# Performance work log

Hardware: AMD Instinct MI355X
Metric: run time of the kernel (lower is better)

Reference implementation:

```python
import jax
import jax.numpy as jnp
from jax import lax
import numpy as np

D_MODEL = 1024
BATCH = 4
SEQ = 8192
DEPTH = 4

CTX_LEN = 256
GRID_W = 64
HEAD_DIM = 64
NA_HEADS = 8
NA_WIDTH = NA_HEADS * HEAD_DIM
NA_KH = 8
NA_KW = 16
LRU_WIDTH = D_MODEL // 2
LRU_BLOCKS = 8
LRU_BLOCK_DIM = LRU_WIDTH // LRU_BLOCKS
LRU_C = 8.0
CONV_W = 4
SWA_Q_HEADS = 8
SWA_KV_HEADS = 2
SWA_Q_WIDTH = SWA_Q_HEADS * HEAD_DIM
SWA_KV_WIDTH = SWA_KV_HEADS * HEAD_DIM
SWA_WINDOW = 128
SWA_BLOCK = 128
ROPE_BASE = 10000.0
D_FF = 4 * D_MODEL
NORM_EPS = 1e-6
MASK_VALUE = -1e30
IN_SIZES = (NA_WIDTH, NA_WIDTH, NA_WIDTH, LRU_WIDTH, LRU_WIDTH, SWA_Q_WIDTH, SWA_KV_WIDTH, SWA_KV_WIDTH, D_MODEL, D_MODEL, D_MODEL)
IN_SPLITS = tuple(sum(IN_SIZES[:i + 1]) for i in range(len(IN_SIZES) - 1))
IN_WIDTH = sum(IN_SIZES)
BRANCH_SIZES = (NA_WIDTH, LRU_WIDTH, SWA_Q_WIDTH)
BRANCH_SPLITS = (NA_WIDTH, NA_WIDTH + LRU_WIDTH)
MIX_WIDTH = sum(BRANCH_SIZES)


def rms_norm(x, g):
    xf = x.astype(jnp.float32)
    y = xf * lax.rsqrt(jnp.mean(xf * xf, axis=-1, keepdims=True) + NORM_EPS)
    return (y * g.astype(jnp.float32)).astype(x.dtype)


def modulate(h, shift, scale):
    return h * (1 + scale) + shift


def heads(t, n):
    return t.reshape(*t.shape[:-1], n, HEAD_DIM)


def axial_rope(n_tokens):
    t = jnp.arange(n_tokens, dtype=jnp.int32)
    row = (t // GRID_W).astype(jnp.float32)
    col = (t % GRID_W).astype(jnp.float32)
    n_freq = HEAD_DIM // 4
    inv_freq = ROPE_BASE ** (-jnp.arange(n_freq, dtype=jnp.float32) / n_freq)
    ang = jnp.concatenate([row[:, None] * inv_freq, col[:, None] * inv_freq], axis=-1)
    return jnp.cos(ang), jnp.sin(ang)


def apply_rope(t, cos, sin):
    tf = t.astype(jnp.float32)
    half = HEAD_DIM // 2
    t1, t2 = tf[..., :half], tf[..., half:]
    cs, sn = cos[None, :, None, :], sin[None, :, None, :]
    return jnp.concatenate([t1 * cs - t2 * sn, t2 * cs + t1 * sn], axis=-1).astype(t.dtype)


def context_attention(q, k, v, sink):
    B, T, H, d = q.shape
    G = k.shape[2]
    R = H // G
    qg = q.reshape(B, T, G, R, d)
    s = jnp.einsum('btgrd,bsgd->bgrts', qg, k, preferred_element_type=jnp.float32) * (d ** -0.5)
    if sink is not None:
        sk = jnp.broadcast_to(sink.astype(jnp.float32).reshape(1, G, R, 1, 1), (B, G, R, T, 1))
        s = jnp.concatenate([s, sk], axis=-1)
    p = jax.nn.softmax(s, axis=-1)
    if sink is not None:
        p = p[..., :-1]
    o = jnp.einsum('bgrts,bsgd->btgrd', p.astype(v.dtype), v)
    return o.reshape(B, T, H, d)


def neighbourhood_attention(q, k, v, kc, vc, rpb):
    B, S, H, d = q.shape
    rows = S // GRID_W
    kh = min(NA_KH, rows)
    kw = NA_KW
    scale = d ** -0.5
    qg = q.reshape(B, rows, GRID_W, H, d)
    kg = k.reshape(B, rows, GRID_W, H, d)
    vg = v.reshape(B, rows, GRID_W, H, d)
    col = np.arange(GRID_W)
    col_start = np.clip(col - kw // 2, 0, GRID_W - kw)
    col_idx = col_start[:, None] + np.arange(kw)[None, :]
    dc = col_idx - col[:, None] + (NA_KW - 1)
    rpb_c = rpb[:, :, dc]

    def one_row(r):
        rs = jnp.clip(r - kh // 2, 0, rows - kh)
        kn = lax.dynamic_slice_in_dim(kg, rs, kh, axis=1)[:, :, col_idx]
        vn = lax.dynamic_slice_in_dim(vg, rs, kh, axis=1)[:, :, col_idx]
        qr = lax.dynamic_index_in_dim(qg, r, axis=1, keepdims=False)
        s_loc = jnp.einsum('bwhd,biwjhd->bhwij', qr, kn, preferred_element_type=jnp.float32) * scale
        dr = rs + jnp.arange(kh) - r + (NA_KH - 1)
        bias = jnp.take(rpb_c, dr, axis=1).transpose(0, 2, 1, 3)
        s_loc = s_loc + bias.astype(jnp.float32)[None]
        s_ctx = jnp.einsum('bwhd,bchd->bhwc', qr, kc, preferred_element_type=jnp.float32) * scale
        logits = jnp.concatenate([s_loc.reshape(B, H, GRID_W, kh * kw), s_ctx], axis=-1)
        p = jax.nn.softmax(logits, axis=-1)
        p_loc = p[..., :kh * kw].reshape(B, H, GRID_W, kh, kw).astype(v.dtype)
        p_ctx = p[..., kh * kw:].astype(v.dtype)
        return (jnp.einsum('bhwij,biwjhd->bwhd', p_loc, vn)
                + jnp.einsum('bhwc,bchd->bwhd', p_ctx, vc))

    out = lax.map(one_row, jnp.arange(rows))
    return out.transpose(1, 0, 2, 3, 4).reshape(B, S, H, d)


def sliding_window_attention(q, k, v, kc, vc, sink):
    B, S, H, d = q.shape
    G = k.shape[2]
    R = H // G
    blk = SWA_BLOCK
    nb = S // blk
    qb = q.reshape(B, nb, blk, G, R, d)

    def band(t):
        tp = jnp.pad(t, ((0, 0), (blk, blk), (0, 0), (0, 0))).reshape(B, nb + 2, blk, G, d)
        return jnp.concatenate([tp[:, :-2], tp[:, 1:-1], tp[:, 2:]], axis=2)

    kb, vb = band(k), band(v)
    qpos = np.arange(blk)[:, None]
    kpos = np.arange(3 * blk)[None, :] - blk
    kabs = np.arange(nb)[:, None] * blk + kpos
    valid = ((np.abs(kpos - qpos) <= SWA_WINDOW)[None]
             & ((kabs >= 0) & (kabs < S))[:, None, :])
    scale = d ** -0.5
    s_loc = jnp.einsum('bnqgrd,bnkgd->bngrqk', qb, kb, preferred_element_type=jnp.float32) * scale
    s_loc = jnp.where(valid[None, :, None, None], s_loc, MASK_VALUE)
    s_ctx = jnp.einsum('bnqgrd,bcgd->bngrqc', qb, kc, preferred_element_type=jnp.float32) * scale
    sk = jnp.broadcast_to(sink.astype(jnp.float32).reshape(1, 1, G, R, 1, 1), (B, nb, G, R, blk, 1))
    p = jax.nn.softmax(jnp.concatenate([s_loc, s_ctx, sk], axis=-1), axis=-1)
    n_loc = 3 * blk
    p_loc = p[..., :n_loc].astype(v.dtype)
    p_ctx = p[..., n_loc:-1].astype(v.dtype)
    o = (jnp.einsum('bngrqk,bnkgd->bnqgrd', p_loc, vb)
         + jnp.einsum('bngrqc,bcgd->bnqgrd', p_ctx, vc))
    return o.reshape(B, S, H, d)


def centred_dwconv(x, w, b):
    T = x.shape[1]
    left = CONV_W // 2
    right = CONV_W - 1 - left
    xp = jnp.pad(x, ((0, 0), (left, right), (0, 0)))
    y = xp[:, 0:T] * w[0]
    for i in range(1, CONV_W):
        y = y + xp[:, i:i + T] * w[i]
    return y + b


def block_diag_linear(x, w, b):
    xb = x.reshape(*x.shape[:-1], LRU_BLOCKS, LRU_BLOCK_DIM)
    y = jnp.einsum('...nc,ncd->...nd', xb, w)
    return y.reshape(x.shape) + b


def rglru_coeffs(u, w_a, b_a, w_x, b_x, lam):
    r = jax.nn.sigmoid(block_diag_linear(u, w_a, b_a).astype(jnp.float32))
    i = jax.nn.sigmoid(block_diag_linear(u, w_x, b_x).astype(jnp.float32))
    log_a = -LRU_C * r * jax.nn.softplus(-lam.astype(jnp.float32))
    a = jnp.exp(log_a)
    mult = jnp.sqrt(-jnp.expm1(2.0 * log_a))
    return a, mult * i * u.astype(jnp.float32)


def linear_scan(a, b, h0, reverse):
    if reverse:
        a, b = jnp.flip(a, axis=1), jnp.flip(b, axis=1)
    b = b.at[:, 0].add(a[:, 0] * h0)

    def combine(l, r):
        return l[0] * r[0], r[0] * l[1] + r[1]

    _, h = lax.associative_scan(combine, (a, b), axis=1)
    return jnp.flip(h, axis=1) if reverse else h


def rg_lru_bidirectional(u_lat, u_ctx, w_a, b_a, w_x, b_x, lam):
    B, _, C = u_lat.shape
    y_lat = jnp.zeros(u_lat.shape, jnp.float32)
    y_ctx = jnp.zeros(u_ctx.shape, jnp.float32)
    for d in range(2):
        rev = d == 1
        a_c, b_c = rglru_coeffs(u_ctx, w_a[d], b_a[d], w_x[d], b_x[d], lam[d])
        h_c = linear_scan(a_c, b_c, jnp.zeros((B, C), jnp.float32), rev)
        h_c_final = h_c[:, 0] if rev else h_c[:, -1]
        a_l, b_l = rglru_coeffs(u_lat, w_a[d], b_a[d], w_x[d], b_x[d], lam[d])
        h_l = linear_scan(a_l, b_l, h_c_final, rev)
        y_lat = y_lat + h_l
        y_ctx = y_ctx + h_c
    return y_lat, y_ctx


def merge_branches(ys, gates, w_branch, w_out):
    w_parts = jnp.split(w_branch, BRANCH_SPLITS, axis=0)
    m = jax.nn.sigmoid(gates[0]) * (ys[0] @ w_parts[0])
    for y, g, w in zip(ys[1:], gates[1:], w_parts[1:]):
        m = m + jax.nn.sigmoid(g) * (y @ w)
    return m @ w_out


def sq_relu_mlp(h, w1, w2):
    return jnp.square(jax.nn.relu(h @ w1)) @ w2


def setup_inputs(seed: int = 0) -> dict:
    key = jax.random.key(seed)
    ks = jax.random.split(key, 24)
    f32 = jnp.float32
    L = DEPTH

    def nrm(k, shape, s):
        return s * jax.random.normal(k, shape, f32)

    u = jax.random.uniform(ks[16], (L, 2, LRU_WIDTH), f32, 0.9, 0.999)
    a0 = u ** (1.0 / LRU_C)
    lru_lambda = jnp.log(a0) - jnp.log1p(-a0)
    return {
        'x': nrm(ks[0], (BATCH, SEQ, D_MODEL), 1.0),
        'c': nrm(ks[1], (BATCH, D_MODEL), 1.0),
        'ctx': nrm(ks[2], (BATCH, CTX_LEN, D_MODEL), 1.0),
        'c_ctx': nrm(ks[3], (D_MODEL,), 1.0),
        'w_mod': nrm(ks[4], (L, D_MODEL, 6 * D_MODEL), 0.5 * D_MODEL ** -0.5),
        'b_mod': nrm(ks[5], (L, 6 * D_MODEL), 0.02),
        'norm1_g': 1.0 + nrm(ks[6], (L, D_MODEL), 0.05),
        'norm2_g': 1.0 + nrm(ks[7], (L, D_MODEL), 0.05),
        'w_in': nrm(ks[8], (L, D_MODEL, IN_WIDTH), D_MODEL ** -0.5),
        'na_rpb': nrm(ks[9], (L, NA_HEADS, 2 * NA_KH - 1, 2 * NA_KW - 1), 0.1),
        'conv_w': nrm(ks[10], (L, CONV_W, LRU_WIDTH), CONV_W ** -0.5),
        'conv_b': nrm(ks[11], (L, LRU_WIDTH), 0.01),
        'lru_wa': nrm(ks[12], (L, 2, LRU_BLOCKS, LRU_BLOCK_DIM, LRU_BLOCK_DIM), LRU_BLOCK_DIM ** -0.5),
        'lru_ba': nrm(ks[13], (L, 2, LRU_WIDTH), 0.01),
        'lru_wx': nrm(ks[14], (L, 2, LRU_BLOCKS, LRU_BLOCK_DIM, LRU_BLOCK_DIM), LRU_BLOCK_DIM ** -0.5),
        'lru_bx': nrm(ks[15], (L, 2, LRU_WIDTH), 0.01),
        'lru_lambda': lru_lambda,
        'swa_sink': nrm(ks[17], (L, SWA_Q_HEADS), 0.5),
        'w_branch': nrm(ks[18], (L, MIX_WIDTH, D_MODEL), NA_WIDTH ** -0.5),
        'w_out': nrm(ks[19], (L, D_MODEL, D_MODEL), D_MODEL ** -0.5),
        'w_ff1': nrm(ks[20], (L, D_MODEL, D_FF), D_MODEL ** -0.5),
        'w_ff2': nrm(ks[21], (L, D_FF, D_MODEL), D_FF ** -0.5),
        'final_g': 1.0 + nrm(ks[22], (D_MODEL,), 0.05),
    }


def reference(x, c, ctx, c_ctx, w_mod, b_mod, norm1_g, norm2_g, w_in, na_rpb, conv_w, conv_b,
              lru_wa, lru_ba, lru_wx, lru_bx, lru_lambda, swa_sink, w_branch, w_out, w_ff1, w_ff2, final_g):
    dt = x.dtype
# ... rest of the reference not shown
```

## Files before the change

### kernel.hip

```cpp
#include <hip/hip_runtime.h>
#include <hip/hip_cooperative_groups.h>
#include <cstdio>
#include <cstdint>
namespace cg = cooperative_groups;

#ifndef N_LAUNCHES
#define N_LAUNCHES 1
#endif

#ifndef USE_XCD_BAR
#define USE_XCD_BAR 1
#endif
#ifndef PROBE_MASK
#define PROBE_MASK 0
#endif
#define LAS __attribute__((address_space(3)))
typedef unsigned short bf16_t;
typedef short bf16x8 __attribute__((ext_vector_type(8)));
typedef short s16x4 __attribute__((ext_vector_type(4)));
typedef float f32x4 __attribute__((ext_vector_type(4)));
typedef unsigned u32x4 __attribute__((ext_vector_type(4)));
typedef unsigned u32x2 __attribute__((ext_vector_type(2)));

constexpr int D = 1024, NB = 4, S = 8192, CTX = 256, ML = NB * S, MC = NB * CTX, MT = ML + MC, NL = 4, DFF = 4096;
// ... 244 lines not shown
    }
};
struct EpiFF1 {
    static constexpr bool PERM = true, KEEP = false;
    bf16_t* Hd;
    __device__ __forceinline__ void operator()(AccT& acc, const pg8::Unit& u, int wr, int wc, int fr, int fq) const {
        const int row0 = u.pm * 256 + wr * 64 + fr, col0 = u.pn * 256 + wc * 32 + 8 * fq;
#pragma unroll
        for (int ai = 0; ai < 2; ++ai)
#pragma unroll
            for (int m = 0; m < 4; ++m) { bf16_t* rowp = Hd + (size_t)(row0 + ai * 128 + m * 16) * DFF + col0;
#pragma unroll
                for (int bj = 0; bj < 2; ++bj) { f32x4 v0 = acc[ai][bj][m][0], v1 = acc[ai][bj][m][1];
#pragma unroll
                    for (int j = 0; j < 4; ++j) { const float a = fmaxf(v0[j], 0.f), b = fmaxf(v1[j], 0.f); v0[j] = a * a; v1[j] = b * b; }
                    u32x4 w; w.x = pk2(v0[0], v0[1]); w.y = pk2(v0[2], v0[3]); w.z = pk2(v1[0], v1[1]); w.w = pk2(v1[2], v1[3]);
                    *(u32x4*)(rowp + bj * 128) = w; } }
    }
};

__device__ __forceinline__ void transpose_item(const float* W, int ldn, int k0, int nsrc0, bf16_t* WT, int ldt, int ndst0, LAS float* scr, int lane) {
#pragma unroll 8
    for (int i = 0; i < 32; ++i) { const int kk = 2 * i + (lane >> 5); scr[kk * 33 + (lane & 31)] = W[(size_t)(k0 + kk) * ldn + nsrc0 + (lane & 31)]; }
    asm volatile("s_waitcnt lgkmcnt(0)" ::: "memory");
    const int c = lane & 7;
#pragma unroll
    for (int j = 0; j < 4; ++j) { const int n = (lane >> 3) + 8 * j; const LAS float* s = scr + (8 * c) * 33 + n;
        u32x4 o; o.x = pk2(s[0 * 33], s[1 * 33]); o.y = pk2(s[2 * 33], s[3 * 33]); o.z = pk2(s[4 * 33], s[5 * 33]); o.w = pk2(s[6 * 33], s[7 * 33]);
        *(u32x4*)(WT + (size_t)(ndst0 + n) * ldt + k0 + 8 * c) = o; }
    asm volatile("s_waitcnt lgkmcnt(0)" ::: "memory");
}
__device__ __forceinline__ void conv_seg(int& base, int gw, int NGW, const float* W, int K, int ldn, int nsrc0, int ncols, bf16_t* WT, int ldt, int ndst0, LAS float* scr, int lane) {
    const int nblk = ncols / 32, nitems = (K / 64) * nblk;
    int first = base + (((gw - base) % NGW) + NGW) % NGW;
    for (int it = first; it < base + nitems; it += NGW) { const int r = it - base, kb = r / nblk, nb = r - kb * nblk;
        transpose_item(W, ldn, 64 * kb, nsrc0 + 32 * nb, WT, ldt, ndst0 + 32 * nb, scr, lane); }
    base += nitems;
}
__device__ __forceinline__ void convert_stage_a(const KArgs& a, int l, int gw, int NGW, LAS float* scr, int) {
    const int lane = lane_id_asm();
    const float* W = a.w_in + (size_t)l * D * WIN; bf16_t* WT = (bf16_t*)(a.ws + WS_WB); int base = 0;
    conv_seg(base, gw, NGW, W, D, WIN, 0, 1024, WT, D, 0, scr, lane);
    conv_seg(base, gw, NGW, W, D, WIN, 1536, 1024, WT, D, 1024, scr, lane);
    conv_seg(base, gw, NGW, W, D, WIN, 2560, 512, WT, D, 2048, scr, lane);
    conv_seg(base, gw, NGW, W, D, WIN, 3072, 256, WT, D, 2560, scr, lane);
    conv_seg(base, gw, NGW, W, D, WIN, 1024, 512, WT, D, 2816, scr, lane);
    conv_seg(base, gw, NGW, W, D, WIN, 3328, 3072, WT, D, 3328, scr, lane);
}
__device__ __forceinline__ void convert_stage_b(const KArgs& a, int l, int gw, int NGW, LAS float* scr, int) {
    const int lane = lane_id_asm();
    bf16_t* WB = (bf16_t*)(a.ws + WS_WB); int base = 0;
    const float* wbr = a.w_branch + (size_t)l * 1536 * D;
    for (int i = 0; i < 3; ++i) conv_seg(base, gw, NGW, wbr + (size_t)i * 512 * D, 512, D, 0, D, WB + WB_BR + i * 524288, 512, 0, scr, lane);
    conv_seg(base, gw, NGW, a.w_out + (size_t)l * D * D, D, D, 0, D, WB + WB_OUT, D, 0, scr, lane);
    conv_seg(base, gw, NGW, a.w_ff1 + (size_t)l * D * DFF, D, DFF, 0, DFF, WB + WB_FF1, D, 0, scr, lane);
    conv_seg(base, gw, NGW, a.w_ff2 + (size_t)l * DFF * D, DFF, D, 0, D, WB + WB_FF2, DFF, 0, scr, lane);
}

__device__ __forceinline__ void phase0(const KArgs& a, LAS unsigned char* lds, int gw, int NGW, int wave, int lane) {
    LAS float* cond = (LAS float*)lds;
    LAS float* red = (LAS float*)(lds + 20480);
    const int tid = wave * 64 + lane;
    for (int i = tid; i < 5 * D; i += 512) { const int v = i >> 10, k = i & 1023; const float cv = v < 4 ? a.c[v * D + k] : a.c_ctx[k]; cond[i] = cv / (1.f + __expf(-cv)); }
    __syncthreads();
    float* mods = (float*)(a.ws + WS_MOD);
    const int col = tid & 127, kq = tid >> 7;
    for (int task = blockIdx.x; task < NL * 48; task += gridDim.x) {
        const int l = task / 48, cc = (task % 48) * 128 + col;
        const float* W = a.w_mod + (size_t)l * D * 6144 + cc;
        float s0 = 0.f, s1 = 0.f, s2 = 0.f, s3 = 0.f, s4 = 0.f;
#pragma unroll 8
        for (int k = kq * 256; k < kq * 256 + 256; ++k) { const float w = W[(size_t)k * 6144];
            s0 += w * cond[k]; s1 += w * cond[1024 + k]; s2 += w * cond[2048 + k]; s3 += w * cond[3072 + k]; s4 += w * cond[4096 + k]; }
        red[(kq * 5 + 0) * 128 + col] = s0; red[(kq * 5 + 1) * 128 + col] = s1; red[(kq * 5 + 2) * 128 + col] = s2; red[(kq * 5 + 3) * 128 + col] = s3; red[(kq * 5 + 4) * 128 + col] = s4;
        __syncthreads();
        for (int o = tid; o < 5 * 128; o += 512) { const int v = o >> 7, c2 = o & 127, ccol = (task % 48) * 128 + c2;
            const float r = red[(0 * 5 + v) * 128 + c2] + red[(1 * 5 + v) * 128 + c2] + red[(2 * 5 + v) * 128 + c2] + red[(3 * 5 + v) * 128 + c2];
            mods[((size_t)l * 5 + v) * 6144 + ccol] = r + a.b_mod[l * 6144 + ccol]; }
        __syncthreads();
    }
    __syncthreads();
    LAS float* scr = (LAS float*)(lds + 32768 + wave * 8448);
    bf16_t* LW = (bf16_t*)(a.ws + WS_LW);
    for (int it = gw; it < NL * 2 * 2 * 8 * 2; it += NGW) { const int half = it & 1, mi = it >> 1, n = mi & 7, mat = (mi >> 3) & 1, ld = mi >> 4;
        const float* W = (mat ? a.lru_wx : a.lru_wa) + ((size_t)ld * 8 + n) * 4096;
        transpose_item(W, 64, 0, 32 * half, LW + ((size_t)(ld * 2 + mat) * 8 + n) * 4096, 64, 32 * half, scr, lane); }
    convert_stage_a(a, 0, gw, NGW, scr, lane);
}

__device__ __forceinline__ void norm_phase(const KArgs& a, int l, bool second, int nrows, int gw, int NGW, int lane, int npart) {
    const bool first_read = (l == 0 && !second);
    const float* srcL = first_read ? a.x : a.out; const float* srcC = first_read ? a.ctx : (const float*)(a.ws + WS_XC);
    float* XC = (float*)(a.ws + WS_XC); bf16_t* H = (bf16_t*)(a.ws + WS_H);
    const float* g = (second ? a.norm2_g : a.norm1_g) + l * D; const float* modl = (const float*)(a.ws + WS_MOD) + (size_t)l * 5 * 6144; const int sidx = second ? 3 : 0;
    for (int row = gw; row < nrows; row += NGW) {
        const float* src = row < ML ? srcL + (size_t)row * D : srcC + (size_t)(row - ML) * D; const int v = row < ML ? (row >> 13) : 4;
        const f32x4* xr = (const f32x4*)src + lane; f32x4 xv[4]; float s = 0.f;
#pragma unroll
        for (int j = 0; j < 4; ++j) xv[j] = xr[64 * j];
        if (row >= ML && npart > 0) {
            const float* PART = (const float*)(a.ws + WS_PART);
            for (int sp = 0; sp < npart; ++sp) { const f32x4* pr = (const f32x4*)(PART + ((size_t)sp * MC + (row - ML)) * D) + lane;
#pragma unroll
                for (int j = 0; j < 4; ++j) xv[j] += pr[64 * j]; }
            f32x4* xw = (f32x4*)(XC + (size_t)(row - ML) * D) + lane;
#pragma unroll
            for (int j = 0; j < 4; ++j) xw[64 * j] = xv[j];
        }
#pragma unroll
        for (int j = 0; j < 4; ++j) s += (xv[j][0] * xv[j][0] + xv[j][1] * xv[j][1]) + (xv[j][2] * xv[j][2] + xv[j][3] * xv[j][3]);
        const float rstd = 1.0f / sqrtf(wave_sum(s) * (1.f / D) + 1e-6f);
        if (first_read) { f32x4* cp = (f32x4*)(row < ML ? a.out + (size_t)row * D : XC + (size_t)(row - ML) * D) + lane;
#pragma unroll
            for (int j = 0; j < 4; ++j) cp[64 * j] = xv[j]; }
        u32x2* o8 = (u32x2*)(H + (size_t)row * D) + lane;
#pragma unroll
        for (int j = 0; j < 4; ++j) { const int c = 4 * lane + 256 * j; const f32x4 gg = *(const f32x4*)(g + c), sh = *(const f32x4*)(modl + v * 6144 + sidx * 1024 + c), sc = *(const f32x4*)(modl + v * 6144 + (sidx + 1) * 1024 + c);
            f32x4 h = xv[j] * rstd * gg * (sc + 1.0f) + sh; u32x2 w; w.x = pk2(h[0], h[1]); w.y = pk2(h[2], h[3]); o8[64 * j] = w; }
    }
}
__device__ __forceinline__ void final_norm(const KArgs& a, int gw, int NGW, int lane) {
    for (int row = gw; row < ML; row += NGW) {
        f32x4* xr = (f32x4*)(a.out + (size_t)row * D) + lane; f32x4 xv[4]; float s = 0.f;
#pragma unroll
        for (int j = 0; j < 4; ++j) { xv[j] = xr[64 * j]; s += (xv[j][0] * xv[j][0] + xv[j][1] * xv[j][1]) + (xv[j][2] * xv[j][2] + xv[j][3] * xv[j][3]); }
        const float rstd = 1.0f / sqrtf(wave_sum(s) * (1.f / D) + 1e-6f);
#pragma unroll
        for (int j = 0; j < 4; ++j) { const f32x4 gg = *(const f32x4*)(a.final_g + 4 * lane + 256 * j); xr[64 * j] = xv[j] * rstd * gg; }
    }
}

struct AttnSt { f32x4 o[4]; float m, l; };
struct KVF { bf16x8 k[4]; bf16x8 v[4]; };
__device__ __forceinline__ void kv_load(KVF& f, const bf16_t* k0p, const bf16_t* k1p, const bf16_t* vp) {
    f.k[0] = *(const bf16x8*)k0p; f.k[1] = *(const bf16x8*)(k0p + 32); f.k[2] = *(const bf16x8*)k1p; f.k[3] = *(const bf16x8*)(k1p + 32);
#pragma unroll
    for (int dt = 0; dt < 4; ++dt) f.v[dt] = *(const bf16x8*)(vp + (size_t)dt * 16 * VTOK);
}
template <class BiasF>
__device__ __forceinline__ void attn_compute(AttnSt& st, const KVF& f, const bf16x8 (&qf)[2], BiasF bias) {
    f32x4 s0 = {0.f, 0.f, 0.f, 0.f}, s1 = {0.f, 0.f, 0.f, 0.f};
    s0 = MFMA16(f.k[0], qf[0], s0); s0 = MFMA16(f.k[1], qf[1], s0); s1 = MFMA16(f.k[2], qf[0], s1); s1 = MFMA16(f.k[3], qf[1], s1);
    float t[8]; const float SC = 0.125f * LOG2E;
#pragma unroll
    for (int j = 0; j < 4; ++j) { t[j] = bias(j, s0[j] * SC); t[4 + j] = bias(4 + j, s1[j] * SC); }
    float bm = fmaxf(fmaxf(fmaxf(t[0], t[1]), fmaxf(t[2], t[3])), fmaxf(fmaxf(t[4], t[5]), fmaxf(t[6], t[7])));
    bm = fmaxf(bm, __shfl_xor(bm, 16)); bm = fmaxf(bm, __shfl_xor(bm, 32));
    const float mn = fmaxf(st.m, bm), alpha = fexp2(st.m - mn); st.m = mn;
    float ls = 0.f;
#pragma unroll
    for (int j = 0; j < 8; ++j) { t[j] = fexp2(t[j] - mn); ls += t[j]; }
    st.l = st.l * alpha + ls;
    u32x4 pw; pw.x = pk2(t[0], t[1]); pw.y = pk2(t[2], t[3]); pw.z = pk2(t[4], t[5]); pw.w = pk2(t[6], t[7]);
    const bf16x8 pf = __builtin_bit_cast(bf16x8, pw);
#pragma unroll
    for (int dt = 0; dt < 4; ++dt) { st.o[dt] *= alpha; st.o[dt] = MFMA16(f.v[dt], pf, st.o[dt]); }
}
__device__ __forceinline__ void attn_init(AttnSt& st) {
#pragma unroll
    for (int dt = 0; dt < 4; ++dt) st.o[dt] = (f32x4){0.f, 0.f, 0.f, 0.f};
    st.m = -1.0e30f; st.l = 0.f;
}
__device__ __forceinline__ void attn_store(const AttnSt& st, float lextra, bf16_t* orow, int lane, bool dry) {
    float l = st.l; l += __shfl_xor(l, 16); l += __shfl_xor(l, 32); l += lextra;
    const float inv = 1.0f / l; const int g = lane >> 4;
#pragma unroll
    for (int dt = 0; dt < 4; ++dt) { const f32x4 o = st.o[dt] * inv; u32x2 w; w.x = pk2(o[0], o[1]); w.y = pk2(o[2], o[3]); if (!dry) *(u32x2*)(orow + 16 * dt + 4 * g) = w; }
}
__device__ __forceinline__ void na_item(const KArgs& a, int l, int item, int lane, bool dry) {
    bf16_t* P = (bf16_t*)(a.ws + WS_P); const bf16_t* VT = (const bf16_t*)(a.ws + WS_VTA);
    const int i = item & 3, h = (item >> 2) & 7, r = (item >> 5) & 127, b = item >> 12;
    const int c16 = lane & 15, g = lane >> 4, kk0 = 8 * (c16 >> 2) + (c16 & 3);
    const int cq = 16 * i + c16; const size_t qrow = (size_t)b * S + r * 64 + cq;
    bf16x8 qf[2]; qf[0] = *(const bf16x8*)(P + qrow * PW + C_QA + h * 64 + 8 * g); qf[1] = *(const bf16x8*)(P + qrow * PW + C_QA + h * 64 + 32 + 8 * g);
    const int c0 = (i == 0) ? 0 : (i == 1 ? 8 : (i == 2 ? 24 : 32));
    const int rs = min(max(r - 4, 0), 120), cs = min(max(cq - 8, 0), 48);
    unsigned okm = 0; int idx0 = c0 + 8 * g - cq + 15;
#pragma unroll
    for (int e = 0; e < 8; ++e) { const int kc = c0 + 8 * g + e; okm |= ((kc >= cs) && (kc < cs + 16)) ? (1u << e) : 0u; }
    const float* rpb = a.na_rpb + ((size_t)l * 8 + h) * 15 * 31;
    const bf16_t* kcol = P + C_KA + h * 64 + 8 * g; const bf16_t* vrow = VT + (size_t)((b * 8 + h) * 64 + c16) * VTOK + 8 * g;
    AttnSt st; attn_init(st);
    KVF cur, nxt; float bc[8], bn[8];
#pragma unroll
    for (int e = 0; e < 8; ++e) { bc[e] = 0.f; bn[e] = 0.f; }
    auto loadblk = [&](int blk, KVF& f, float (&bb)[8]) {
        if (blk < 8) { const int R = rs + blk; const size_t tok0 = (size_t)R * 64 + c0; const bf16_t* kp = kcol + ((size_t)b * S + tok0 + kk0) * PW;
            kv_load(f, kp, kp + (size_t)4 * PW, vrow + tok0);
            const float* rp = rpb + (R - r + 7) * 31;
#pragma unroll
            for (int e = 0; e < 8; ++e) bb[e] = rp[min(max(idx0 + e, 0), 30)];
        } else { const int cb = blk - 8; const bf16_t* kp = kcol + ((size_t)ML + b * CTX + 32 * cb + kk0) * PW; kv_load(f, kp, kp + (size_t)4 * PW, vrow + 8192 + 32 * cb); }
    };
    loadblk(0, cur, bc);
    for (int blk = 0; blk < 16; ++blk) {
        loadblk(blk < 15 ? blk + 1 : 15, nxt, bn);
        if (blk < 8) attn_compute(st, cur, qf, [&](int e, float s) { return ((okm >> e) & 1u) ? s + bc[e] * LOG2E : NEGBIG; });
        else attn_compute(st, cur, qf, [](int, float s) { return s; });
        cur = nxt;
#pragma unroll
        for (int e = 0; e < 8; ++e) bc[e] = bn[e];
    }
    attn_store(st, 0.f, P + qrow * PW + C_QA + h * 64, lane, dry);
}
__device__ __forceinline__ void ctx_item(const KArgs& a, int l, int item, bool swa, int lane, bool dry) {
    bf16_t* P = (bf16_t*)(a.ws + WS_P);
    const int i = item & 15, h = (item >> 4) & 7, b = item >> 7;
    const int c16 = lane & 15, g = lane >> 4, kk0 = 8 * (c16 >> 2) + (c16 & 3);
    const size_t qrow = (size_t)ML + b * CTX + 16 * i + c16; const int qc = (swa ? C_QS : C_QA) + h * 64;
    bf16x8 qf[2]; qf[0] = *(const bf16x8*)(P + qrow * PW + qc + 8 * g); qf[1] = *(const bf16x8*)(P + qrow * PW + qc + 32 + 8 * g);
    const bf16_t* kcol = P + (swa ? C_KS + (h >> 2) * 64 : C_KA + h * 64) + 8 * g;
    const bf16_t* vrow = (swa ? (const bf16_t*)(a.ws + WS_VTS) + (size_t)((b * 2 + (h >> 2)) * 64 + c16) * VTOK : (const bf16_t*)(a.ws + WS_VTA) + (size_t)((b * 8 + h) * 64 + c16) * VTOK) + 8 * g;
    AttnSt st; attn_init(st);
    for (int cb = 0; cb < 8; ++cb) { KVF f; const bf16_t* kp = kcol + ((size_t)ML + b * CTX + 32 * cb + kk0) * PW; kv_load(f, kp, kp + (size_t)4 * PW, vrow + 8192 + 32 * cb);
        attn_compute(st, f, qf, [](int, float s) { return s; }); }
    const float lex = swa ? fexp2(a.swa_sink[l * 8 + h] * LOG2E - st.m) : 0.f;
    attn_store(st, lex, P + qrow * PW + qc, lane, dry);
}
__device__ __forceinline__ float inv_freq(int f) { return exp2f(-(float)f * (13.287712379549449f / 16.0f)); }
__device__ __forceinline__ void rope_cs(int pos, int f, float& c, float& s) {
    const float ang = (float)pos * inv_freq(f); float rev = ang * 0.15915494309189535f; rev -= rintf(rev);
    c = __builtin_amdgcn_cosf(rev); s = __builtin_amdgcn_sinf(rev);
}
__device__ __forceinline__ void rope_q(bf16x8 (&qf)[2], int tq, int g) {
    const int pos = (g < 2) ? (tq >> 6) : (tq & 63);
    u32x4 w0 = __builtin_bit_cast(u32x4, qf[0]), w1 = __builtin_bit_cast(u32x4, qf[1]);
#pragma unroll
    for (int q = 0; q < 4; ++q) {
        float c0, s0, c1, s1; rope_cs(pos, 8 * (g & 1) + 2 * q, c0, s0); rope_cs(pos, 8 * (g & 1) + 2 * q + 1, c1, s1);
        const float a0 = bflo(w0[q]), a1 = bfhi(w0[q]), b0 = bflo(w1[q]), b1 = bfhi(w1[q]);
        w0[q] = pk2(a0 * c0 - b0 * s0, a1 * c1 - b1 * s1); w1[q] = pk2(b0 * c0 + a0 * s0, b1 * c1 + a1 * s1);
    }
    qf[0] = __builtin_bit_cast(bf16x8, w0); qf[1] = __builtin_bit_cast(bf16x8, w1);
}
__device__ __forceinline__ void swa_item(const KArgs& a, int l, int item, int, bool dry) {
    const int lane = lane_id_asm();
    bf16_t* P = (bf16_t*)(a.ws + WS_P); const bf16_t* VT = (const bf16_t*)(a.ws + WS_VTS);
    const int qt = item & 511, hp = (item >> 9) & 1, kvh = (item >> 10) & 1, b = item >> 11, h0 = 4 * kvh + 2 * hp;
    const int c16 = lane & 15, g = lane >> 4, kk0 = 8 * (c16 >> 2) + (c16 & 3);
    const int tq = 16 * qt + c16; const size_t qrow = (size_t)b * S + tq;
    bf16x8 qa[2], qb[2];
    qa[0] = *(const bf16x8*)(P + qrow * PW + C_QS + h0 * 64 + 8 * g); qa[1] = *(const bf16x8*)(P + qrow * PW + C_QS + h0 * 64 + 32 + 8 * g);
    qb[0] = *(const bf16x8*)(P + qrow * PW + C_QS + h0 * 64 + 64 + 8 * g); qb[1] = *(const bf16x8*)(P + qrow * PW + C_QS + h0 * 64 + 96 + 8 * g);
    rope_q(qa, tq, g); rope_q(qb, tq, g);
    const bf16_t* kcol = P + C_KS + kvh * 64 + 8 * g; const bf16_t* vrow = VT + (size_t)((b * 2 + kvh) * 64 + c16) * VTOK + 8 * g;
    AttnSt sa, sb; attn_init(sa); attn_init(sb);
    const int kstart = 16 * qt - 128;
    int bfirst = 0, blast = 8; while (kstart + 32 * bfirst + 31 < 0) ++bfirst; while (kstart + 32 * blast >= S) --blast;
    const int nblk = (blast - bfirst + 1) + 8;
    KVF cur, nxt;
    auto loadblk = [&](int q, KVF& f) {
        const int lb = bfirst + q;
        if (lb <= blast) { const int k0 = kstart + 32 * lb; const int ka = min(max(k0 + kk0, 0), S - 1), kb = min(max(k0 + kk0 + 4, 0), S - 1), vt = min(max(k0 + 8 * g, 0), S - 8);
            kv_load(f, kcol + ((size_t)b * S + ka) * PW, kcol + ((size_t)b * S + kb) * PW, VT + (size_t)((b * 2 + kvh) * 64 + c16) * VTOK + vt);
        } else { const int cb = lb - blast - 1; const bf16_t* kp = kcol + ((size_t)ML + b * CTX + 32 * cb + kk0) * PW; kv_load(f, kp, kp + (size_t)4 * PW, vrow + 8192 + 32 * cb); }
    };
    loadblk(0, cur);
    for (int q = 0; q < nblk; ++q) {
        loadblk(q + 1 < nblk ? q + 1 : q, nxt);
        const int lb = bfirst + q;
        if (lb <= blast) { const int kbase = kstart + 32 * lb + 8 * g;
            auto msk = [&](int e, float s) { const int k = kbase + e, dlt = k - tq; return ((k >= 0) && (k < S) && (dlt <= 128) && (dlt >= -128)) ? s : NEGBIG; };
            attn_compute(sa, cur, qa, msk); attn_compute(sb, cur, qb, msk);
        } else { attn_compute(sa, cur, qa, [](int, float s) { return s; }); attn_compute(sb, cur, qb, [](int, float s) { return s; }); }
        cur = nxt;
    }
    attn_store(sa, fexp2(a.swa_sink[l * 8 + h0] * LOG2E - sa.m), P + qrow * PW + C_QS + h0 * 64, lane, dry);
    attn_store(sb, fexp2(a.swa_sink[l * 8 + h0 + 1] * LOG2E - sb.m), P + qrow * PW + C_QS + h0 * 64 + 64, lane, dry);
}
__device__ __forceinline__ void rope_k_phase(const KArgs& a, int gw, int NGW, int lane, bool dry) {
    bf16_t* P = (bf16_t*)(a.ws + WS_P);
    const int hd = lane >> 5, i = lane & 31;
    for (int row = gw; row < ML; row += NGW) {
        const int t = row & (S - 1); const int pos = (i < 16) ? (t >> 6) : (t & 63);
        float c, s; rope_cs(pos, i & 15, c, s);
        bf16_t* p = P + (size_t)row * PW + C_KS + hd * 64;
        const float t1 = bf2f(p[i]), t2 = bf2f(p[i + 32]);
        const unsigned w = pk2(t1 * c - t2 * s, t2 * c + t1 * s);
        if (!dry) { p[i] = (bf16_t)(w & 0xffff); p[i + 32] = (bf16_t)(w >> 16); }
    }
}

__device__ __forceinline__ float neg_expm1(float x) {
    const float ser = -x * (1.f + x * (0.5f + x * (0.16666667f + x * (0.041666668f + x * (0.0083333338f + x * 0.0013888889f)))));
    return x > -0.25f ? ser : 1.f - __expf(x);
}
template <int DIR, bool WRITE>
__device__ __forceinline__ void lru_sweep(const KArgs& a, int l, int b, int n, int sp, float (&carry)[4], float (&arun)[4], int lane, bool dry = false) {
    bf16_t* P = (bf16_t*)(a.ws + WS_P); float* HT = (float*)(a.ws + WS_H); const bf16_t* LW = (const bf16_t*)(a.ws + WS_LW);
    const int c16 = lane & 15, g = lane >> 4; const int gg = DIR ? 3 - g : g;
    const bool lat = sp < 64; const int rowbase = lat ? b * S : ML + b * CTX, seglen = lat ? S : CTX, t0 = (lat ? sp : sp - 64) * 128;
    float ba[4], bx[4], spc[4];
#pragma unroll
    for (int nt = 0; nt < 4; ++nt) { const int ch = n * 64 + 16 * nt + c16, o = (l * 2 + DIR) * 512 + ch;
        ba[nt] = a.lru_ba[o]; bx[nt] = a.lru_bx[o]; const float lam = a.lru_lambda[o]; spc[nt] = (lam < -15.f) ? -lam : log1pf(__expf(-lam)); }
    const bf16_t* lwa = LW + ((size_t)((l * 2 + DIR) * 2 + 0) * 8 + n) * 4096 + c16 * 64 + 8 * g;
    const bf16_t* lwx = LW + ((size_t)((l * 2 + DIR) * 2 + 1) * 8 + n) * 4096 + c16 * 64 + 8 * g;
    const float* cw = a.conv_w + (size_t)l * 4 * 512; const float* cbias = a.conv_b + (size_t)l * 512;
    const int srcm = DIR ? lane + 16 : lane - 16, srcm2 = DIR ? lane + 32 : lane - 32, srct = DIR ? c16 : 48 + c16;
    for (int ti = 0; ti < 8; ++ti) {
        asm volatile("" ::: "memory");
        const int tile = DIR ? 7 - ti : ti; const int tt = t0 + 16 * tile; const int t = tt + c16;
        int lv = lane; asm volatile("" : "+v"(lv)); const int idt = (lv & 15) - 8 * (lv >> 4);
        bf16x8 uf[2];
#pragma unroll
        for (int ks = 0; ks < 2; ++ks) { const int chb = n * 64 + 32 * ks + 8 * g;
            f32x4 u0 = *(const f32x4*)(cbias + chb), u1 = *(const f32x4*)(cbias + chb + 4);
#pragma unroll
            for (int i = 0; i < 4; ++i) { const int tp = t + i - 2; const bool ok = (tp >= 0) && (tp < seglen); const int tc = min(max(tp, 0), seglen - 1);
                const u32x4 xw = *(const u32x4*)(P + (size_t)(rowbase + tc) * PW + C_XB + chb);
                f32x4 w0 = *(const f32x4*)(cw + i * 512 + chb), w1 = *(const f32x4*)(cw + i * 512 + chb + 4);
                if (!ok) { w0 = (f32x4){0.f, 0.f, 0.f, 0.f}; w1 = w0; }
                u0[0] += w0[0] * bflo(xw[0]); u0[1] += w0[1] * bfhi(xw[0]); u0[2] += w0[2] * bflo(xw[1]); u0[3] += w0[3] * bfhi(xw[1]);
                u1[0] += w1[0] * bflo(xw[2]); u1[1] += w1[1] * bfhi(xw[2]); u1[2] += w1[2] * bflo(xw[3]); u1[3] += w1[3] * bfhi(xw[3]); }
            u32x4 pw; pw.x = pk2(u0[0], u0[1]); pw.y = pk2(u0[2], u0[3]); pw.z = pk2(u1[0], u1[1]); pw.w = pk2(u1[2], u1[3]);
            uf[ks] = __builtin_bit_cast(bf16x8, pw); }
#pragma unroll
        for (int nt = 0; nt < 4; ++nt) {
            f32x4 ga = {0.f, 0.f, 0.f, 0.f}, gx = ga, ud = ga;
#pragma unroll
            for (int ks = 0; ks < 2; ++ks) {
                const bf16x8 wa = *(const bf16x8*)(lwa + nt * 1024 + 32 * ks), wx = *(const bf16x8*)(lwx + nt * 1024 + 32 * ks);
                bf16x8 idf;
#pragma unroll
                for (int j = 0; j < 8; ++j) idf[j] = (32 * ks + j == 16 * nt + idt) ? (short)0x3F80 : (short)0;
                ga = MFMA16(uf[ks], wa, ga); gx = MFMA16(uf[ks], wx, gx); ud = MFMA16(uf[ks], idf, ud);
            }
            float av[4], bv[4];
#pragma unroll
            for (int j = 0; j < 4; ++j) {
                const float r = frcp(1.f + __expf(-(ga[j] + ba[nt]))), ii = frcp(1.f + __expf(-(gx[j] + bx[nt])));
                const float la = -8.0f * r * spc[nt];
                av[j] = __expf(la); bv[j] = sqrtf(neg_expm1(2.0f * la)) * ii * ud[j];
            }
            float Pj[4], Hj[4];
#pragma unroll
            for (int jj = 0; jj < 4; ++jj) { const int j = DIR ? 3 - jj : jj;
                if (jj == 0) { Pj[0] = av[j]; Hj[0] = bv[j]; } else { Pj[jj] = Pj[jj - 1] * av[j]; Hj[jj] = av[j] * Hj[jj - 1] + bv[j]; } }
            float Ai = Pj[3], Hi = Hj[3];
            { const float A1 = __shfl(Ai, srcm), H1 = __shfl(Hi, srcm); if (gg >= 1) { Hi = Ai * H1 + Hi; Ai = Ai * A1; } }
            { const float A2 = __shfl(Ai, srcm2), H2 = __shfl(Hi, srcm2); if (gg >= 2) { Hi = Ai * H2 + Hi; Ai = Ai * A2; } }
            float Ae = __shfl(Ai, srcm), He = __shfl(Hi, srcm); if (gg == 0) { Ae = 1.f; He = 0.f; }
            const float At = __shfl(Ai, srct), Ht = __shfl(Hi, srct);
            const float cin = Ae * carry[nt] + He;
            if (WRITE) {
#pragma unroll
                for (int jj = 0; jj < 4; ++jj) { const int j = DIR ? 3 - jj : jj; const float hv = Hj[jj] + Pj[jj] * cin;
                    const size_t row = (size_t)(rowbase + tt + 4 * g + j); const int ch = n * 64 + 16 * nt + c16;
                    if (DIR == 0) HT[row * 512 + ch] = hv;
                    else { bf16_t* gp = P + row * PW + C_GB + ch; const float gbv = bf2f(*gp); const float y = HT[row * 512 + ch] + hv;
                        const float z = 0.7978845608028654f * (gbv + 0.044715f * gbv * gbv * gbv); const float th = 1.f - 2.f * frcp(1.f + __expf(2.f * z));
                        const float ge = 0.5f * gbv * (1.f + th); if (!dry) *gp = (bf16_t)(pk2(y * ge, 0.f) & 0xffff); } }
            }
            carry[nt] = At * carry[nt] + Ht; arun[nt] *= At;
        }
    }
}
__device__ __forceinline__ void lru_pass1_item(const KArgs& a, int l, int item, int lane) {
    const int dir = item & 1, n = (item >> 1) & 7, rest = item >> 4, sp = rest % 66, b = rest / 66;
    float carry[4] = {0.f, 0.f, 0.f, 0.f}, arun[4] = {1.f, 1.f, 1.f, 1.f};
    if (dir) lru_sweep<1, false>(a, l, b, n, sp, carry, arun, lane); else lru_sweep<0, false>(a, l, b, n, sp, carry, arun, lane);
    float* SUM = (float*)(a.ws + WS_SUM);
    if (lane < 16) {
#pragma unroll
        for (int nt = 0; nt < 4; ++nt) { float* p = SUM + ((size_t)((b * 66 + sp) * 2 + dir) * 512 + n * 64 + 16 * nt + lane) * 2; p[0] = arun[nt]; p[1] = carry[nt]; }
    }
}
__device__ __forceinline__ void lru_fold(const float* SUM, int b, int p, int dir, int n, int c16, float (&carry)[4]) {
#pragma unroll
    for (int nt = 0; nt < 4; ++nt) { const float* q = SUM + ((size_t)((b * 66 + p) * 2 + dir) * 512 + n * 64 + 16 * nt + c16) * 2; carry[nt] = q[0] * carry[nt] + q[1]; }
}
__device__ __forceinline__ void lru_pass2_item(const KArgs& a, int l, int item, int lane, bool dry) {
    const int n = item & 7, rest = item >> 3, sp = rest % 66, b = rest / 66; const int c16 = lane & 15;
    const float* SUM = (const float*)(a.ws + WS_SUM);
    float carry[4] = {0.f, 0.f, 0.f, 0.f}, arun[4] = {1.f, 1.f, 1.f, 1.f};
    if (sp < 64) { lru_fold(SUM, b, 64, 0, n, c16, carry); lru_fold(SUM, b, 65, 0, n, c16, carry); for (int p = 0; p < sp; ++p) lru_fold(SUM, b, p, 0, n, c16, carry); }
    else if (sp == 65) lru_fold(SUM, b, 64, 0, n, c16, carry);
    lru_sweep<0, true>(a, l, b, n, sp, carry, arun, lane);
#pragma unroll
    for (int nt = 0; nt < 4; ++nt) carry[nt] = 0.f;
    if (sp < 64) { lru_fold(SUM, b, 65, 1, n, c16, carry); lru_fold(SUM, b, 64, 1, n, c16, carry); for (int p = 63; p > sp; --p) lru_fold(SUM, b, p, 1, n, c16, carry); }
    else if (sp == 64) lru_fold(SUM, b, 65, 1, n, c16, carry);
    lru_sweep<1, true>(a, l, b, n, sp, carry, arun, lane, dry);
}


#define XB_TMO      128
#define XB_XCNT(j)  (256  + 64 * (j))
#define XB_XSUB(j)  (1280 + 64 * (j))
#define XB_XGEN(j)  (2304 + 64 * (j))
#define XB_TOP      3328
#define XB_TOPGEN   3392
#define XCD_BAR_WORDS 3456
#define XB_SPIN_CAP (1u << 18)
__device__ __forceinline__ unsigned xb_ld(unsigned* p)              { return __hip_atomic_load(p, __ATOMIC_RELAXED, __HIP_MEMORY_SCOPE_AGENT); }
__device__ __forceinline__ unsigned xb_add(unsigned* p, unsigned v) { return __hip_atomic_fetch_add(p, v, __ATOMIC_RELAXED, __HIP_MEMORY_SCOPE_AGENT); }
__device__ __forceinline__ unsigned xb_xcc_id() { return (unsigned)__builtin_amdgcn_s_getreg((3 << 11) | 20) & 0xFu; }
#define XB_SPIN(cond, bar) do { unsigned _sp = 0; while (cond) { __builtin_amdgcn_s_sleep(1); \
    if ((++_sp & 255u) == 0u) { if (xb_ld(&(bar)[XB_TMO])) break; if (_sp > XB_SPIN_CAP) { atomicAdd(&(bar)[XB_TMO], 1u); break; } } } } while (0)
struct XcdBarrier { unsigned* bar; unsigned x; volatile LAS unsigned* st; };
__device__ __forceinline__ XcdBarrier xcd_barrier_post(unsigned* bar, volatile LAS unsigned* st) {
    XcdBarrier b; b.bar = bar; b.x = xb_xcc_id(); b.st = st;
    if (threadIdx.x == 0) (void)xb_add(&bar[XB_XCNT(b.x)], 1u);
    return b;
}
__device__ __forceinline__ void xcd_barrier_complete(unsigned* bar, unsigned x, unsigned& nloc, unsigned& nx) {
    const unsigned G = gridDim.x * gridDim.y * gridDim.z;
    unsigned sum, cnt, mine, sp = 0u;
    for (;;) {
        sum = 0u; cnt = 0u; mine = 0u;
#pragma unroll
        for (unsigned j = 0; j < 16; ++j) { const unsigned c = xb_ld(&bar[XB_XCNT(j)]); sum += c; cnt += (c > 0u) ? 1u : 0u; mine = (j == x) ? c : mine; }
        if (sum == G) break;
        __builtin_amdgcn_s_sleep(1);
        if ((++sp & 255u) == 0u) { if (xb_ld(&bar[XB_TMO])) break; if (sp > XB_SPIN_CAP) { atomicAdd(&bar[XB_TMO], 1u); break; } }
    }
    nloc = mine > 0u ? mine : 1u; nx = cnt > 0u ? cnt : 1u;
}
__device__ __forceinline__ void xcd_barrier(const XcdBarrier& b) {
    asm volatile("s_waitcnt vmcnt(0)" ::: "memory");
    __syncthreads();
    if (threadIdx.x == 0) {
        unsigned* bar = b.bar;
        __builtin_amdgcn_s_waitcnt(0);
        unsigned nloc = b.st[0], nx = b.st[1];
        if (nloc == 0u) { xcd_barrier_complete(bar, b.x, nloc, nx); b.st[0] = nloc; b.st[1] = nx; }
        const unsigned old = xb_add(&bar[XB_XSUB(b.x)], 1u);
        const unsigned gen = old / nloc;
        if (old + 1u == (gen + 1u) * nloc) {
            __builtin_amdgcn_fence(__ATOMIC_RELEASE, "agent");
            asm volatile("s_waitcnt vmcnt(0)" ::: "memory");
            const unsigned og = xb_add(&bar[XB_TOP], 1u);
            const unsigned tg = og / nx;
            if (og + 1u == (tg + 1u) * nx) xb_add(&bar[XB_TOPGEN], 1u);
            else XB_SPIN(xb_ld(&bar[XB_TOPGEN]) == tg, bar);
            __builtin_amdgcn_fence(__ATOMIC_ACQUIRE, "agent");
            xb_add(&bar[XB_XGEN(b.x)], 1u);
            asm volatile("s_waitcnt vmcnt(0)" ::: "memory");
        } else {
            XB_SPIN(xb_ld(&bar[XB_XGEN(b.x)]) == gen, bar);
            __builtin_amdgcn_fence(__ATOMIC_ACQUIRE, "agent");
            asm volatile("s_waitcnt vmcnt(0)" ::: "memory");
        }
    }
    __syncthreads();
}

__global__ void __launch_bounds__(512, 2) fwd_kernel(KArgs a) {
    extern __shared__ __attribute__((aligned(16))) unsigned char smem[];
    LAS unsigned char* lds = (LAS unsigned char*)smem;
    cg::grid_group grid = cg::this_grid();
    const int G = gridDim.x, NGW = G * 8;
    const int wave = __builtin_amdgcn_readfirstlane(threadIdx.x >> 6);
    volatile LAS unsigned* bst = (volatile LAS unsigned*)(lds + 131072);
    if (threadIdx.x < 2) bst[threadIdx.x] = 0u;
    __syncthreads();
    XcdBarrier xbar; xbar.bar = (unsigned*)(a.ws + WS_BAR); xbar.x = 0; xbar.st = bst;
    if (a.ph_hi - a.ph_lo > 1) xbar = xcd_barrier_post((unsigned*)(a.ws + WS_BAR), bst);
    for (int ph = a.ph_lo; ph < a.ph_hi; ++ph) {
        bf16_t* P = (bf16_t*)(a.ws + WS_P); bf16_t* H = (bf16_t*)(a.ws + WS_H); bf16_t* WB = (bf16_t*)(a.ws + WS_WB);
        float* XC = (float*)(a.ws + WS_XC);
        int lane = lane_id_asm(); const int gw = blockIdx.x * 8 + wave;
        if (ph == 0) phase0(a, lds, gw, NGW, wave, lane);
        else if (ph == 37) final_norm(a, gw, NGW, lane);
        else {
            const int l = (ph - 1) / 9, k = (ph - 1) % 9; const bool lastl = (l == NL - 1); const int Mrows = lastl ? ML : MT;
            const float* modl = (const float*)(a.ws + WS_MOD) + (size_t)l * 5 * 6144;
            const int reps = ((PROBE_MASK >> k) & 1) ? 2 : 1;
            for (int rep = 0; rep < reps; ++rep) { const bool dry = (rep + 1 < reps);
            if (rep) { xcd_barrier(xbar); lane = lane_id_asm(); }
            if (k == 0) {
                norm_phase(a, l, false, MT, gw, NGW, lane, l > 0 ? 8 : 0);
                if (l > 0) convert_stage_a(a, l, gw, NGW, (LAS float*)(lds + wave * 8448), lane);
            } else if (k == 1) {
                pg8::Gemm g{H, WB, 1}; pg8::Order So; So.init(MT, WIN, G, blockIdx.x, 1, D);
                EpiIn E{P, (bf16_t*)(a.ws + WS_VTA), (bf16_t*)(a.ws + WS_VTS)};
                #ifndef NO_EPIIN
                pg8::gemm_phase<EpiIn, D, D, D>(lds, g, So, E, wave);
#endif
            } else if (k == 2) {
                convert_stage_b(a, l, gw, NGW, (LAS float*)(lds + wave * 8448), lane);
                rope_k_phase(a, gw, NGW, lane, dry);
                constexpr int N1 = NB * 66 * 8 * 2, N2 = N1 + NB * 128 * 8 * 4 / 2, N3 = N2 + NB * 8 * 16;
                unsigned* ctr = (unsigned*)(a.ws + WS_BAR) + 8 * (2 * l + 0 + 2 * NL * rep);
                for (;;) {
                    int it = 0; if (lane == 0) it = (int)__hip_atomic_fetch_add(ctr, 1u, __ATOMIC_RELAXED, __HIP_MEMORY_SCOPE_AGENT);
                    it = __builtin_amdgcn_readfirstlane(it);
                    if (it >= (lastl ? N2 : N3)) break;
                    if (it < N1) lru_pass1_item(a, l, it, lane);
                    else if (it < N2) { na_item(a, l, 2 * (it - N1), lane, dry); na_item(a, l, 2 * (it - N1) + 1, lane, dry); }
                    else ctx_item(a, l, it - N2, false, lane, dry);
                }
            } else if (k == 3) {
                constexpr int N1 = NB * 66 * 8, N2 = N1 + NB * 4 * 512, N3 = N2 + NB * 8 * 16;
                unsigned* ctr = (unsigned*)(a.ws + WS_BAR) + 8 * (2 * l + 1 + 2 * NL * rep);
                for (;;) {
                    int it = 0; if (lane == 0) it = (int)__hip_atomic_fetch_add(ctr, 1u, __ATOMIC_RELAXED, __HIP_MEMORY_SCOPE_AGENT);
                    it = __builtin_amdgcn_readfirstlane(it);
                    if (it >= (lastl ? N2 : N3)) break;
                    if (it < N1) lru_pass2_item(a, l, it, lane, dry);
                    else if (it < N2) swa_item(a, l, it - N1, lane, dry);
                    else ctx_item(a, l, it - N2, true, lane, dry);
                }
            } else if (k == 4) {
                pg8::Gemm g{P, WB + WB_BR, 3}; pg8::Order So; So.init(Mrows, D, G, blockIdx.x, 3, 512);
                EpiMerge E{P, H};
                #ifndef NO_EPIMERGE
                pg8::gemm_phase<EpiMerge, PW, 512, 512, C_QA, C_GB, C_QS, 524288>(lds, g, So, E, wave);
#endif
            } else if (k == 5) {
                pg8::Gemm g{H, WB + WB_OUT, 1}; pg8::Order So; So.init(ML, D, G, blockIdx.x, 1, D, lastl ? 0 : MC / 256, 4);
                EpiRes E{a.out, XC, modl, 2, dry, (float*)(a.ws + WS_PART)};
#ifndef NO_EPIRES
                pg8::gemm_phase<EpiRes, D, D, D>(lds, g, So, E, wave);
#endif
            } else if (k == 8) {
                pg8::Gemm g{P, WB + WB_FF2, 1}; pg8::Order So; So.init(ML, D, G, blockIdx.x, 1, DFF, lastl ? 0 : MC / 256, 8);
                EpiRes E{a.out, XC, modl, 5, dry, (float*)(a.ws + WS_PART)};
#ifndef NO_EPIRES
                pg8::gemm_phase<EpiRes, DFF, DFF, DFF>(lds, g, So, E, wave);
#endif
            } else if (k == 6) {
                norm_phase(a, l, true, Mrows, gw, NGW, lane, lastl ? 0 : 4);
            } else if (k == 7) {
                pg8::Gemm g{H, WB + WB_FF1, 1}; pg8::Order So; So.init(Mrows, DFF, G, blockIdx.x, 1, D);
                EpiFF1 E{P};
                #ifndef NO_EPIFF1
                pg8::gemm_phase<EpiFF1, D, D, D>(lds, g, So, E, wave);
#endif
            }
            }
        }
        if (ph + 1 < a.ph_hi) { if (ph == 0 || !USE_XCD_BAR) { __syncthreads(); grid.sync(); } else xcd_barrier(xbar); if ((PROBE_MASK >> 9) & 1) xcd_barrier(xbar); }
    }
}

extern "C" void kernel_launch(void* const* d_in, const int* in_sizes, int n_in, void* d_out, int out_size, void* d_ws, size_t ws_size, hipStream_t stream) {
    static int grid = 0;
    if (grid == 0) {
        if (n_in != 23 || ws_size < WS_END) { fprintf(stderr, "kernel_launch: unexpected n_in %d or ws_size %zu (< %zu)\n", n_in, ws_size, (size_t)WS_END); grid = -1; return; }
        int dev = 0, cus = 0, per_cu = 0;
        hipGetDevice(&dev); hipDeviceGetAttribute(&cus, hipDeviceAttributeMultiprocessorCount, dev);
        if (hipFuncSetAttribute((const void*)fwd_kernel, hipFuncAttributeMaxDynamicSharedMemorySize, LDS_BYTES) != hipSuccess) { fprintf(stderr, "hipFuncSetAttribute failed\n"); grid = -1; return; }
        if (hipOccupancyMaxActiveBlocksPerMultiprocessor(&per_cu, (const void*)fwd_kernel, 512, LDS_BYTES) != hipSuccess || per_cu < 1) { fprintf(stderr, "occupancy query: %d\n", per_cu); per_cu = 1; }
        (void)hipGetLastError();
        grid = cus;
    }
    if (grid < 0) return;
    KArgs a{};
    const float** f = (const float**)&a;
    for (int i = 0; i < 23; ++i) f[i] = (const float*)d_in[i];
    a.out = (float*)d_out; a.ws = (unsigned char*)d_ws;
#if N_LAUNCHES == 1
    a.ph_lo = 0; a.ph_hi = 38;
    if (hipMemsetAsync((unsigned char*)d_ws + WS_BAR, 0, XCD_BAR_WORDS * 4, stream) != hipSuccess) { fprintf(stderr, "memset failed\n"); return; }
    void* args[] = {&a};
    hipError_t e = hipLaunchCooperativeKernel((const void*)fwd_kernel, dim3(grid), dim3(512), args, LDS_BYTES, stream);
    if (e != hipSuccess) fprintf(stderr, "cooperative launch failed: %s (grid %d)\n", hipGetErrorString(e), grid);
#else
    for (int ph = 0; ph < 38; ++ph) { a.ph_lo = ph; a.ph_hi = ph + 1; hipLaunchKernelGGL(fwd_kernel, dim3(grid), dim3(512), LDS_BYTES, stream, a); }
#endif
}
```

Measured before the change: 9.935 ms.

## Vectorize LRU hidden-state I/O and parallelize pass-2 carry folding across lane groups

```diff
diff --git a/kernel.hip b/kernel.hip
--- a/kernel.hip
+++ b/kernel.hip
@@ -570,6 +570,14 @@
         asm volatile("" ::: "memory");
         const int tile = DIR ? 7 - ti : ti; const int tt = t0 + 16 * tile; const int t = tt + c16;
         int lv = lane; asm volatile("" : "+v"(lv)); const int idt = (lv & 15) - 8 * (lv >> 4);
+        f32x4* HT4 = (f32x4*)HT + ((size_t)((rowbase + tt) >> 2) + g) * 512 + n * 64 + c16;
+        f32x4 htv[4]; unsigned short gbr[4][4];
+        if (WRITE && DIR == 1) {
+#pragma unroll
+            for (int nt = 0; nt < 4; ++nt) { htv[nt] = HT4[16 * nt];
+#pragma unroll
+                for (int j = 0; j < 4; ++j) gbr[nt][j] = P[(size_t)(rowbase + tt + 4 * g + j) * PW + C_GB + n * 64 + 16 * nt + c16]; }
+        }
         bf16x8 uf[2];
 #pragma unroll
         for (int ks = 0; ks < 2; ++ks) { const int chb = n * 64 + 32 * ks + 8 * g;
@@ -599,7 +607,7 @@
             for (int j = 0; j < 4; ++j) {
                 const float r = frcp(1.f + __expf(-(ga[j] + ba[nt]))), ii = frcp(1.f + __expf(-(gx[j] + bx[nt])));
                 const float la = -8.0f * r * spc[nt];
-                av[j] = __expf(la); bv[j] = sqrtf(neg_expm1(2.0f * la)) * ii * ud[j];
+                av[j] = __expf(la); bv[j] = __builtin_amdgcn_sqrtf(neg_expm1(2.0f * la)) * ii * ud[j];
             }
             float Pj[4], Hj[4];
 #pragma unroll
@@ -612,13 +620,17 @@
             const float At = __shfl(Ai, srct), Ht = __shfl(Hi, srct);
             const float cin = Ae * carry[nt] + He;
             if (WRITE) {
-#pragma unroll
-                for (int jj = 0; jj < 4; ++jj) { const int j = DIR ? 3 - jj : jj; const float hv = Hj[jj] + Pj[jj] * cin;
-                    const size_t row = (size_t)(rowbase + tt + 4 * g + j); const int ch = n * 64 + 16 * nt + c16;
-                    if (DIR == 0) HT[row * 512 + ch] = hv;
-                    else { bf16_t* gp = P + row * PW + C_GB + ch; const float gbv = bf2f(*gp); const float y = HT[row * 512 + ch] + hv;
+                f32x4 hv4;
+#pragma unroll
+                for (int jj = 0; jj < 4; ++jj) { const int j = DIR ? 3 - jj : jj; hv4[j] = Hj[jj] + Pj[jj] * cin; }
+                if (DIR == 0) HT4[16 * nt] = hv4;
+                else {
+#pragma unroll
+                    for (int j = 0; j < 4; ++j) { const float gbv = bf2f(gbr[nt][j]); const float y = htv[nt][j] + hv4[j];
                         const float z = 0.7978845608028654f * (gbv + 0.044715f * gbv * gbv * gbv); const float th = 1.f - 2.f * frcp(1.f + __expf(2.f * z));
-                        const float ge = 0.5f * gbv * (1.f + th); if (!dry) *gp = (bf16_t)(pk2(y * ge, 0.f) & 0xffff); } }
+                        const float ge = 0.5f * gbv * (1.f + th);
+                        if (!dry) P[(size_t)(rowbase + tt + 4 * g + j) * PW + C_GB + n * 64 + 16 * nt + c16] = (bf16_t)(pk2(y * ge, 0.f) & 0xffff); }
+                }
             }
             carry[nt] = At * carry[nt] + Ht; arun[nt] *= At;
         }
@@ -634,24 +646,39 @@
         for (int nt = 0; nt < 4; ++nt) { float* p = SUM + ((size_t)((b * 66 + sp) * 2 + dir) * 512 + n * 64 + 16 * nt + lane) * 2; p[0] = arun[nt]; p[1] = carry[nt]; }
     }
 }
-__device__ __forceinline__ void lru_fold(const float* SUM, int b, int p, int dir, int n, int c16, float (&carry)[4]) {
-#pragma unroll
-    for (int nt = 0; nt < 4; ++nt) { const float* q = SUM + ((size_t)((b * 66 + p) * 2 + dir) * 512 + n * 64 + 16 * nt + c16) * 2; carry[nt] = q[0] * carry[nt] + q[1]; }
+template <int DIR>
+__device__ __forceinline__ void lru_carry(const float* SUM, int b, int n, int sp, int lane, float (&carry)[4]) {
+    typedef float f32x2v __attribute__((ext_vector_type(2)));
+    const int c16 = lane & 15, g = lane >> 4;
+    const int npred = DIR ? 65 - sp : (sp < 64 ? sp + 2 : sp - 64);
+    const int q = (npred + 3) >> 2, i0 = g * q, i1 = min(i0 + q, npred);
+    float Ac[4] = {1.f, 1.f, 1.f, 1.f}, Hc[4] = {0.f, 0.f, 0.f, 0.f};
+    for (int i = i0; i < i1; i += 4) {
+        f32x2v v[4][4];
+#pragma unroll
+        for (int u = 0; u < 4; ++u) { const int ii = min(i + u, i1 - 1); const int p = DIR ? 65 - ii : (ii < 2 ? 64 + ii : ii - 2);
+#pragma unroll
+            for (int nt = 0; nt < 4; ++nt) { v[u][nt] = *(const f32x2v*)(SUM + ((size_t)((b * 66 + p) * 2 + DIR) * 512 + n * 64 + 16 * nt + c16) * 2); if (i + u >= i1) v[u][nt] = (f32x2v){1.f, 0.f}; } }
+#pragma unroll
+        for (int u = 0; u < 4; ++u)
+#pragma unroll
+            for (int nt = 0; nt < 4; ++nt) { Hc[nt] = v[u][nt].x * Hc[nt] + v[u][nt].y; Ac[nt] = v[u][nt].x * Ac[nt]; }
+    }
+#pragma unroll
+    for (int nt = 0; nt < 4; ++nt) { float c = 0.f;
+#pragma unroll
+        for (int gi = 0; gi < 4; ++gi) { const float Ag = __shfl(Ac[nt], c16 + 16 * gi), Hg = __shfl(Hc[nt], c16 + 16 * gi); c = Ag * c + Hg; }
+        carry[nt] = c; }
 }
 __device__ __forceinline__ void lru_pass2_item(const KArgs& a, int l, int item, int lane, bool dry) {
-    const int n = item & 7, rest = item >> 3, sp = rest % 66, b = rest / 66; const int c16 = lane & 15;
+    const int n = item & 7, rest = item >> 3, sp = rest % 66, b = rest / 66;
     const float* SUM = (const float*)(a.ws + WS_SUM);
-    float carry[4] = {0.f, 0.f, 0.f, 0.f}, arun[4] = {1.f, 1.f, 1.f, 1.f};
-    if (sp < 64) { lru_fold(SUM, b, 64, 0, n, c16, carry); lru_fold(SUM, b, 65, 0, n, c16, carry); for (int p = 0; p < sp; ++p) lru_fold(SUM, b, p, 0, n, c16, carry); }
-    else if (sp == 65) lru_fold(SUM, b, 64, 0, n, c16, carry);
+    float carry[4], arun[4] = {1.f, 1.f, 1.f, 1.f};
+    lru_carry<0>(SUM, b, n, sp, lane, carry);
     lru_sweep<0, true>(a, l, b, n, sp, carry, arun, lane);
-#pragma unroll
-    for (int nt = 0; nt < 4; ++nt) carry[nt] = 0.f;
-    if (sp < 64) { lru_fold(SUM, b, 65, 1, n, c16, carry); lru_fold(SUM, b, 64, 1, n, c16, carry); for (int p = 63; p > sp; --p) lru_fold(SUM, b, p, 1, n, c16, carry); }
-    else if (sp == 64) lru_fold(SUM, b, 65, 1, n, c16, carry);
+    lru_carry<1>(SUM, b, n, sp, lane, carry);
     lru_sweep<1, true>(a, l, b, n, sp, carry, arun, lane, dry);
 }
-
 
 #define XB_TMO      128
 #define XB_XCNT(j)  (256  + 64 * (j))
@@ -755,8 +782,8 @@
                     int it = 0; if (lane == 0) it = (int)__hip_atomic_fetch_add(ctr, 1u, __ATOMIC_RELAXED, __HIP_MEMORY_SCOPE_AGENT);
                     it = __builtin_amdgcn_readfirstlane(it);
                     if (it >= (lastl ? N2 : N3)) break;
-                    if (it < N1) lru_pass1_item(a, l, it, lane);
-                    else if (it < N2) { na_item(a, l, 2 * (it - N1), lane, dry); na_item(a, l, 2 * (it - N1) + 1, lane, dry); }
+                    if (it < N1) { if ((PROBE_MASK >> 12) & 1) lru_pass1_item(a, l, it, lane); lru_pass1_item(a, l, it, lane); }
+                    else if (it < N2) { if ((PROBE_MASK >> 13) & 1) { na_item(a, l, 2 * (it - N1), lane, true); na_item(a, l, 2 * (it - N1) + 1, lane, true); } na_item(a, l, 2 * (it - N1), lane, dry); na_item(a, l, 2 * (it - N1) + 1, lane, dry); }
                     else ctx_item(a, l, it - N2, false, lane, dry);
                 }
             } else if (k == 3) {
@@ -766,8 +793,8 @@
                     int it = 0; if (lane == 0) it = (int)__hip_atomic_fetch_add(ctr, 1u, __ATOMIC_RELAXED, __HIP_MEMORY_SCOPE_AGENT);
                     it = __builtin_amdgcn_readfirstlane(it);
                     if (it >= (lastl ? N2 : N3)) break;
-                    if (it < N1) lru_pass2_item(a, l, it, lane, dry);
-                    else if (it < N2) swa_item(a, l, it - N1, lane, dry);
+                    if (it < N1) { if ((PROBE_MASK >> 14) & 1) lru_pass2_item(a, l, it, lane, true); lru_pass2_item(a, l, it, lane, dry); }
+                    else if (it < N2) { if ((PROBE_MASK >> 15) & 1) swa_item(a, l, it - N1, lane, true); swa_item(a, l, it - N1, lane, dry); }
                     else ctx_item(a, l, it - N2, true, lane, dry);
                 }
             } else if (k == 4) {
```

Result: faster. 9.599 ms (-3.4%).
